# Optimization experiments

Measured on AMD Instinct MI355X. Metric: run time of the kernel, lower is better.

Reference implementation:

```python
"""Two-layer bidirectional hybrid encoder trunk (interleaved token mixers + PEER channel mixer).

Layer i uses token mixer (i mod 2): mixer 0 = short gated convolution (LFM2 style),
mixer 1 = windowed grouped-query attention (+-128 tokens) with per-head sink logit and a
shared T5 relative-position bias. Every layer is followed by a product-key expert
retrieval channel mixer (PEER). Pre-RMSNorm, plain residual adds, final RMSNorm.

Input  x: (BATCH, SEQ, D_MODEL) float32
Output  : (BATCH, SEQ, D_MODEL)
"""
import math
import jax, jax.numpy as jnp
from jax import lax

D_MODEL = 1024
BATCH = 2
SEQ = 8192
DEPTH = 2

N_MIXERS = 2
N_CONV_LAYERS = (DEPTH + N_MIXERS - 1) // N_MIXERS
N_ATTN_LAYERS = DEPTH // N_MIXERS
CONV_WIDTH = 3
N_HEADS = 16
N_KV_HEADS = 4
HEAD_DIM = D_MODEL // N_HEADS
GROUP = N_HEADS // N_KV_HEADS
WINDOW = 128
BLOCK = 128
NEG_INF = -1e30
N_BUCKETS = 32
MAX_DISTANCE = 128
PEER_HEADS = 8
N_KEYS = 128
N_EXPERTS = N_KEYS * N_KEYS
PEER_TOPK = 16
QUERY_DIM = 256
SUB_DIM = QUERY_DIM // 2
PEER_CHUNK = 128
RMS_EPS = 1e-6


def _rmsnorm(x, g):
    xf = x.astype(jnp.float32)
    y = xf * lax.rsqrt(jnp.mean(xf * xf, axis=-1, keepdims=True) + RMS_EPS)
    return (y * g.astype(jnp.float32)).astype(x.dtype)


def _short_conv_mixer(x, w_in, w_conv, w_out):
    gate_b, gate_c, h = jnp.split(x @ w_in, 3, axis=-1)
    y = lax.conv_general_dilated(
        gate_c * h, w_conv[:, None, :].astype(h.dtype),
        window_strides=(1,), padding=((CONV_WIDTH // 2, CONV_WIDTH // 2),),
        dimension_numbers=("NWC", "WIO", "NWC"), feature_group_count=D_MODEL)
    return (gate_b * y) @ w_out


def _t5_bucket(rel):
    half = N_BUCKETS // 2
    max_exact = half // 2
    ret = jnp.where(rel > 0, half, 0)
    n = jnp.abs(rel)
    nf = jnp.maximum(n, 1).astype(jnp.float32)
    large = max_exact + (jnp.log(nf / max_exact) / math.log(MAX_DISTANCE / max_exact)
                         * (half - max_exact)).astype(jnp.int32)
    large = jnp.minimum(large, half - 1)
    return ret + jnp.where(n < max_exact, n, large)


def _windowed_gqa(x, w_qkv, sink, w_o, rel_bias):
    bsz, s, _ = x.shape
    nb = s // BLOCK
    qkv = x @ w_qkv
    q = qkv[..., :N_HEADS * HEAD_DIM].reshape(bsz, nb, BLOCK, N_KV_HEADS, GROUP, HEAD_DIM)
    k = qkv[..., N_HEADS * HEAD_DIM:(N_HEADS + N_KV_HEADS) * HEAD_DIM].reshape(bsz, s, N_KV_HEADS, HEAD_DIM)
    v = qkv[..., (N_HEADS + N_KV_HEADS) * HEAD_DIM:].reshape(bsz, s, N_KV_HEADS, HEAD_DIM)

    def band(t):
        tp = jnp.pad(t, ((0, 0), (BLOCK, BLOCK), (0, 0), (0, 0)))
        tb = tp.reshape(bsz, nb + 2, BLOCK, N_KV_HEADS, HEAD_DIM)
        return jnp.concatenate([tb[:, :-2], tb[:, 1:-1], tb[:, 2:]], axis=2)

    kw, vw = band(k), band(v)
    scores = jnp.einsum("bnqhgd,bnkhd->bnhgqk", q, kw).astype(jnp.float32) / math.sqrt(HEAD_DIM)

    qi = jnp.arange(BLOCK)[:, None]
    kj = jnp.arange(3 * BLOCK)[None, :]
    rel = kj - BLOCK - qi
    bias = rel_bias[_t5_bucket(rel)].astype(jnp.float32)
    bias = jnp.transpose(bias, (2, 0, 1)).reshape(N_KV_HEADS, GROUP, BLOCK, 3 * BLOCK)
    kpos = jnp.arange(nb)[:, None] * BLOCK - BLOCK + jnp.arange(3 * BLOCK)[None, :]
    valid = (jnp.abs(rel) <= WINDOW)[None] & ((kpos >= 0) & (kpos < s))[:, None, :]
    logits = jnp.where(valid[None, :, None, None], scores + bias, NEG_INF)

    sink_logit = jnp.broadcast_to(sink.astype(jnp.float32).reshape(N_KV_HEADS, GROUP, 1, 1),
                                  logits.shape[:-1] + (1,))
    probs = jax.nn.softmax(jnp.concatenate([logits, sink_logit], axis=-1), axis=-1)[..., :-1]
    out = jnp.einsum("bnhgqk,bnkhd->bnqhgd", probs.astype(vw.dtype), vw)
    return out.reshape(bsz, s, N_HEADS * HEAD_DIM) @ w_o


def _peer(xn, w_q, subkeys, u_tab, v_tab):
    bsz, s, d = xn.shape
    t = xn.reshape(-1, d)
    n_tok = t.shape[0]
    q = (t @ w_q).reshape(n_tok, PEER_HEADS, 2, SUB_DIM)
    sc = jnp.einsum("thpd,hpnd->thpn", q, subkeys).astype(jnp.float32)
    sv, si = lax.top_k(sc, PEER_TOPK)
    cand = (sv[:, :, 0, :, None] + sv[:, :, 1, None, :]).reshape(n_tok, PEER_HEADS, PEER_TOPK * PEER_TOPK)
    cidx = (si[:, :, 0, :, None] * N_KEYS + si[:, :, 1, None, :]).reshape(n_tok, PEER_HEADS, PEER_TOPK * PEER_TOPK)
    top_v, pos = lax.top_k(cand, PEER_TOPK)
    idx = jnp.take_along_axis(cidx, pos, axis=-1)
    g = jax.nn.softmax(top_v, axis=-1)

    n_chunks = n_tok // PEER_CHUNK
    n_sel = PEER_HEADS * PEER_TOPK

    def expert_block(args):
        xc, ic, gc = args
        u = jnp.take(u_tab, ic, axis=0)
        h = jnp.einsum("cd,ced->ce", xc, u)
        a = gc.astype(xc.dtype) * jax.nn.gelu(h, approximate=False)
        return jnp.einsum("ce,ced->cd", a, jnp.take(v_tab, ic, axis=0))

    out = lax.map(expert_block, (t.reshape(n_chunks, PEER_CHUNK, d),
                                 idx.reshape(n_chunks, PEER_CHUNK, n_sel),
                                 g.reshape(n_chunks, PEER_CHUNK, n_sel)))
    return out.reshape(bsz, s, d)


def setup_inputs(seed: int = 0) -> dict:
    key = jax.random.key(seed)
    ks = jax.random.split(key, 20)
    D = D_MODEL
    nrm = lambda k, shape, scale: jax.random.normal(k, shape, jnp.float32) * scale
    qkv_cols = (N_HEADS + 2 * N_KV_HEADS) * HEAD_DIM
    return {
        "x": nrm(ks[0], (BATCH, SEQ, D), 1.0),
        "conv_norm_g": 1.0 + nrm(ks[1], (N_CONV_LAYERS, D), 0.02),
        "conv_w_in": nrm(ks[2], (N_CONV_LAYERS, D, 3 * D), D ** -0.5),
        "conv_w": nrm(ks[3], (N_CONV_LAYERS, CONV_WIDTH, D), CONV_WIDTH ** -0.5),
        "conv_w_out": nrm(ks[4], (N_CONV_LAYERS, D, D), D ** -0.5),
        "attn_norm_g": 1.0 + nrm(ks[5], (N_ATTN_LAYERS, D), 0.02),
        "attn_w_qkv": nrm(ks[6], (N_ATTN_LAYERS, D, qkv_cols), D ** -0.5),
        "attn_sink": nrm(ks[7], (N_ATTN_LAYERS, N_HEADS), 0.5),
        "attn_w_o": nrm(ks[8], (N_ATTN_LAYERS, N_HEADS * HEAD_DIM, D), (N_HEADS * HEAD_DIM) ** -0.5),
        "rel_bias": nrm(ks[9], (N_BUCKETS, N_HEADS), 0.1),
        "ffn_norm_g": 1.0 + nrm(ks[10], (DEPTH, D), 0.02),
        "peer_w_q": nrm(ks[11], (DEPTH, D, PEER_HEADS * QUERY_DIM), D ** -0.5),
        "peer_subkeys": nrm(ks[12], (DEPTH, PEER_HEADS, 2, N_KEYS, SUB_DIM), SUB_DIM ** -0.5),
        "peer_u": nrm(ks[13], (DEPTH, N_EXPERTS, D), D ** -0.5),
        "peer_v": nrm(ks[14], (DEPTH, N_EXPERTS, D), D ** -0.5),
        "final_norm_g": 1.0 + nrm(ks[15], (D,), 0.02),
    }


def reference(x, conv_norm_g, conv_w_in, conv_w, conv_w_out, attn_norm_g, attn_w_qkv,
              attn_sink, attn_w_o, rel_bias, ffn_norm_g, peer_w_q, peer_subkeys,
              peer_u, peer_v, final_norm_g):
    for i in range(DEPTH):
        j = i // N_MIXERS
        if i % N_MIXERS == 0:
            x = x + _short_conv_mixer(_rmsnorm(x, conv_norm_g[j]), conv_w_in[j], conv_w[j], conv_w_out[j])
        else:
            x = x + _windowed_gqa(_rmsnorm(x, attn_norm_g[j]), attn_w_qkv[j], attn_sink[j],
                                  attn_w_o[j], rel_bias)
        x = x + _peer(_rmsnorm(x, ffn_norm_g[i]), peer_w_q[i], peer_subkeys[i], peer_u[i], peer_v[i])
    return _rmsnorm(x, final_norm_g)
```

## Files before the change

### kernel.hip

```cpp
#include <hip/hip_runtime.h>
#include <cstdio>
#include <cstdint>
namespace pg8 {
#define PG8_LAS __attribute__((address_space(3)))
typedef unsigned short bf16_t;
typedef short bf16x8 __attribute__((ext_vector_type(8)));
typedef float f32x4 __attribute__((ext_vector_type(4)));
typedef unsigned u32x4 __attribute__((ext_vector_type(4)));
constexpr int BM = 256, BK = 64, HALF = 128, HTB = HALF * BK * 2  , STAGE_BYTES = 8 * HTB, NXCD = 8, WGM = 8;

__host__ __device__ __forceinline__ int lds_byte(int r, int c) { const int st = (r >> 4) * 2 + (c >> 5), rr = r & 15, cc = c & 31, ob = rr * 64 + cc * 2; return st * 1024 + (ob ^ (((ob >> 9) & 1) << 5)); }
__host__ __device__ __forceinline__ void stage_rc(int b, int& R, int& C) { const int st = b / 1024, sb = b % 1024, swz = sb ^ (((sb >> 9) & 1) << 5); R = (st >> 1) * 16 + swz / 64; C = (st & 1) * 32 + (swz % 64) / 2; }
__host__ __device__ __forceinline__ int perm32(int rho) { const int n = rho >> 4, i = rho & 15; return 8 * (i >> 2) + 4 * n + (i & 3); }

struct Unit { int pm, pn; };
struct Gemm { const bf16_t* A; const bf16_t* Bt; int M, N, K; };

struct StaticOrder {
    int nM, nN, nwg, G, c;
    __host__ __device__ void init(int M, int N, int G_, int c_) { nM = M / BM; nN = N / BM; nwg = nM * nN; G = G_; c = c_; }
    __host__ __device__ bool next(int i, Unit& u) const {
        const long L = (long)i * G + c; if (L >= nwg) return false;
        int wgid = (int)L; { const int q = nwg / NXCD, r = nwg % NXCD, xcd = wgid % NXCD, off = wgid / NXCD; wgid = (xcd < r ? xcd * (q + 1) : r * (q + 1) + (xcd - r) * q) + off; }
        const int nig = WGM * nN, gid = wgid / nig, fm = gid * WGM, gsz = (nM - fm) < WGM ? (nM - fm) : WGM;
// ... 6 lines not shown
__device__ __forceinline__ unsigned cvt_pk_bf16(float lo, float hi) { unsigned r; asm volatile("v_cvt_pk_bf16_f32 %0, %1, %2" : "=v"(r) : "v"(lo), "v"(hi)); return r; }
typedef unsigned u32x2 __attribute__((ext_vector_type(2)));
__device__ __forceinline__ float row_rstd(const float* ss, int row) {
    const f32x4* p = (const f32x4*)(ss + (size_t)row * 16);
    const f32x4 a = p[0], b = p[1], c = p[2], d = p[3];
    const float s = (((a[0] + a[1]) + (a[2] + a[3])) + ((b[0] + b[1]) + (b[2] + b[3]))) + (((c[0] + c[1]) + (c[2] + c[3])) + ((d[0] + d[1]) + (d[2] + d[3])));
    return __builtin_amdgcn_rsqf(s * (1.0f / 1024.0f) + 1e-6f);
}
struct EpiBf16RS {
    static constexpr bool PERM = true, AFTER_DRAIN = false;
    bf16_t* O0; int ld0; int nt0; bf16_t* O1; bf16_t* O2; int ld1; const float* ss;
    __device__ __forceinline__ void operator()(const f32x4 (&acc)[2][2][4][2], const Unit& u, int wr, int wc, int fr, int fq) const {
        bf16_t* base; int ld, colt;
        if (u.pn < nt0) { base = O0; ld = ld0; colt = u.pn * BM; } else if (u.pn == nt0) { base = O1; ld = ld1; colt = 0; } else { base = O2; ld = ld1; colt = (u.pn - nt0 - 1) * BM; }
        const int row0 = u.pm * BM + wr * 64 + fr, col0 = colt + wc * 32 + 8 * fq;
#pragma unroll
        for (int ai = 0; ai < 2; ++ai)
#pragma unroll
            for (int m = 0; m < 4; ++m) { const int row = row0 + ai * HALF + m * 16; const float rs = row_rstd(ss, row); bf16_t* rowp = base + (size_t)row * ld + col0;
#pragma unroll
                for (int bj = 0; bj < 2; ++bj) { const f32x4 v0 = acc[ai][bj][m][0] * rs, v1 = acc[ai][bj][m][1] * rs;
                    u32x4 w; w.x = cvt_pk_bf16(v0[0], v0[1]); w.y = cvt_pk_bf16(v0[2], v0[3]); w.z = cvt_pk_bf16(v1[0], v1[1]); w.w = cvt_pk_bf16(v1[2], v1[3]);
                    *(u32x4*)(rowp + bj * HALF) = w; } }
    }
};
template <bool BASEF32> struct EpiResid {
    static constexpr bool PERM = true, AFTER_DRAIN = false;
    const float* basef; bf16_t* xb; float* ss;
    __device__ __forceinline__ void operator()(const f32x4 (&acc)[2][2][4][2], const Unit& u, int wr, int wc, int fr, int fq) const {
        const int row0 = u.pm * BM + wr * 64 + fr, col0 = u.pn * BM + wc * 32 + 8 * fq;
#pragma unroll
        for (int ai = 0; ai < 2; ++ai)
#pragma unroll
            for (int m = 0; m < 4; ++m) { const int row = row0 + ai * HALF + m * 16; float sq = 0.f;
#pragma unroll
                for (int bj = 0; bj < 2; ++bj) { const size_t off = (size_t)row * 1024 + col0 + bj * HALF;
                    f32x4 b0, b1;
                    if (BASEF32) { b0 = *(const f32x4*)(basef + off); b1 = *(const f32x4*)(basef + off + 4); }
                    else { const u32x4 w = *(const u32x4*)(xb + off);
                        b0 = (f32x4){__uint_as_float(w.x << 16), __uint_as_float(w.x & 0xffff0000u), __uint_as_float(w.y << 16), __uint_as_float(w.y & 0xffff0000u)};
                        b1 = (f32x4){__uint_as_float(w.z << 16), __uint_as_float(w.z & 0xffff0000u), __uint_as_float(w.w << 16), __uint_as_float(w.w & 0xffff0000u)}; }
                    const f32x4 o0 = b0 + acc[ai][bj][m][0], o1 = b1 + acc[ai][bj][m][1];
                    sq += ((o0[0] * o0[0] + o0[1] * o0[1]) + (o0[2] * o0[2] + o0[3] * o0[3])) + ((o1[0] * o1[0] + o1[1] * o1[1]) + (o1[2] * o1[2] + o1[3] * o1[3]));
                    u32x4 w; w.x = cvt_pk_bf16(o0[0], o0[1]); w.y = cvt_pk_bf16(o0[2], o0[3]); w.z = cvt_pk_bf16(o1[0], o1[1]); w.w = cvt_pk_bf16(o1[2], o1[3]);
                    *(u32x4*)(xb + off) = w; }
                sq += __shfl_xor(sq, 16); sq += __shfl_xor(sq, 32);
// ... 219 lines not shown
        unsigned nloc = b.st[0], nx = b.st[1];
        if (nloc == 0u) { xcd_barrier_complete(bar, b.x, nloc, nx); b.st[0] = nloc; b.st[1] = nx; }
        const unsigned old = xb_add(&bar[XB_XSUB(b.x)], 1u);
        const unsigned gen = old / nloc;
        if (old + 1u == (gen + 1u) * nloc) {
            __builtin_amdgcn_fence(__ATOMIC_RELEASE, "agent");
            asm volatile("s_waitcnt vmcnt(0)" ::: "memory");
            const unsigned og = xb_add(&bar[XB_TOP], 1u);
            const unsigned tg = og / nx;
            if (og + 1u == (tg + 1u) * nx) xb_add(&bar[XB_TOPGEN], 1u);
            else XB_SPIN(xb_ld(&bar[XB_TOPGEN]) == tg, bar);
            __builtin_amdgcn_fence(__ATOMIC_ACQUIRE, "agent");
            xb_add(&bar[XB_XGEN(b.x)], 1u);
            asm volatile("s_waitcnt vmcnt(0)" ::: "memory");
        } else {
            XB_SPIN(xb_ld(&bar[XB_XGEN(b.x)]) == gen, bar);
            __builtin_amdgcn_fence(__ATOMIC_ACQUIRE, "agent");
            asm volatile("s_waitcnt vmcnt(0)" ::: "memory");
        }
    }
    __syncthreads();
}

DI void p0_transpose_item(const float* W, int K, int N, bf16* WT, LAS float* scr, int item, int lane, const float* gain, int nscaled, float cscale) {
    const int nblk = N / 32, kb = item / nblk, nb = item % nblk, k0 = 64 * kb, n0 = 32 * nb;
    float tv[32];
#pragma unroll
    for (int i = 0; i < 32; ++i) tv[i] = W[(size_t)(k0 + 2 * i + (lane >> 5)) * N + n0 + (lane & 31)];
#pragma unroll
    for (int i = 0; i < 32; ++i) { const int kk = 2 * i + (lane >> 5); float v = tv[i]; if (gain) v *= gain[k0 + kk]; scr[kk * 33 + (lane & 31)] = v; }
    LDS_WAIT();
    const int c = lane & 7;
#pragma unroll
    for (int j = 0; j < 4; ++j) { const int n = (lane >> 3) + 8 * j; const LAS float* s = scr + (8 * c) * 33 + n; const float cs = (n0 + n < nscaled) ? cscale : 1.f;
        v4u o; o.x = pk2(s[0 * 33] * cs, s[1 * 33] * cs); o.y = pk2(s[2 * 33] * cs, s[3 * 33] * cs); o.z = pk2(s[4 * 33] * cs, s[5 * 33] * cs); o.w = pk2(s[6 * 33] * cs, s[7 * 33] * cs);
        *(v4u*)(WT + (size_t)(n0 + n) * K + k0 + 8 * c) = o; }
    LDS_WAIT();
}
DI void table_blocks(const float* pu, const float* pv, const float* ffn_g, unsigned char* U8, unsigned char* V8, size_t b0, size_t b1, size_t w, size_t nw, int lane) {
    constexpr size_t NB = (size_t)2 * NEXP * D / 2048;
    for (size_t blk = b0 + w; blk < b1; blk += nw) { const bool isv = blk >= NB; const size_t bb = isv ? blk - NB : blk; const int layer = (int)(bb / (NB / 2));
        const float* src = (isv ? pv : pu) + bb * 2048; unsigned char* dst = (isv ? V8 : U8) + bb * 2048;
        f32x4 v[8];
#pragma unroll
        for (int j = 0; j < 8; ++j) v[j] = __builtin_nontemporal_load((const f32x4*)(src + 256 * j) + lane);
#pragma unroll
        for (int j = 0; j < 8; ++j) { unsigned wd;
            if (isv) { const f32x4 t = v[j] * 1024.0f; int wi = __builtin_amdgcn_cvt_pk_fp8_f32(t[0], t[1], 0, false); wi = __builtin_amdgcn_cvt_pk_fp8_f32(t[2], t[3], wi, true); wd = (unsigned)wi; }
            else { const f32x4 g = *((const f32x4*)(ffn_g + layer * D + 256 * (j & 3)) + lane); const f32x4 t = v[j] * g * 512.0f; wd = 0u;
#pragma unroll
                for (int e = 0; e < 4; ++e) { const int qi = (int)__builtin_rintf(fminf(fmaxf(t[e], -127.f), 127.f)); wd |= ((unsigned)qi & 0xffu) << (8 * e); } }
            *((unsigned*)(dst + 256 * j) + lane) = wd; } }
}
struct P0Args { const float *x, *conv_g, *w_in, *w_out, *attn_g, *w_qkv, *w_o, *ffn_g, *w_pq, *subk, *pu, *pv;
                bf16 *WinT, *WoutT, *WqkvT, *WoT, *WpqT, *SKb; unsigned char *U8, *V8; bf16* XB; float* SS0; };
DI void p0_prologue(const P0Args& a, LAS unsigned char* lds, int vcu, int G, int wave, int lane, int tid) {
    LAS float* scr = (LAS float*)(lds + wave * 16384);
    const int gw = vcu * NWAVES + wave, NGW = G * NWAVES;
    constexpr int I_IN = 16 * (NIN / 32), I_OUT = 16 * (D / 32), I_QKV = 16 * (NQKV / 32), I_O = I_OUT;
    constexpr int NITEMS = I_IN + I_OUT + I_QKV + I_O;
    for (int it = gw; it < NITEMS; it += NGW) {
        int r = it;
        if (r < I_IN) { p0_transpose_item(a.w_in, D, NIN, a.WinT, scr, r, lane, a.conv_g, 0, 1.f); continue; } r -= I_IN;
        if (r < I_OUT) { p0_transpose_item(a.w_out, D, D, a.WoutT, scr, r, lane, nullptr, 0, 1.f); continue; } r -= I_OUT;
        if (r < I_QKV) { p0_transpose_item(a.w_qkv, D, NQKV, a.WqkvT, scr, r, lane, a.attn_g, 1024, QSCALE); continue; } r -= I_QKV;
        p0_transpose_item(a.w_o, D, D, a.WoT, scr, r, lane, nullptr, 0, 1.f);
    }
    { const int fr = lane & 15, fq = lane >> 4;
      for (int task = gw; task < 2 * 16 * 8 * 16; task += NGW) { const int kc = task & 15, nt = (task >> 4) & 7, hp = (task >> 7) & 15, l = task >> 11;
        const float* skp = a.subk + ((size_t)(l * 16 + hp) * 128 + nt * 16 + fr) * 128 + fq * 8;
        bf16x8 bfr[4];
#pragma unroll
        for (int ks = 0; ks < 4; ++ks) { const f32x4 v0 = *(const f32x4*)(skp + ks * 32), v1 = *(const f32x4*)(skp + ks * 32 + 4);
            v4u w; w.x = pk2(v0[0], v0[1]); w.y = pk2(v0[2], v0[3]); w.z = pk2(v1[0], v1[1]); w.w = pk2(v1[2], v1[3]); bfr[ks] = __builtin_bit_cast(bf16x8, w); }
#pragma unroll 1
        for (int kt = 0; kt < 4; ++kt) { const int k0 = kc * 64 + kt * 16;
            const float* wp = a.w_pq + ((size_t)l * D + k0 + fr) * NPQ + hp * 128 + fq * 8;
            f32x4 acc = {0.f, 0.f, 0.f, 0.f};
#pragma unroll
            for (int ks = 0; ks < 4; ++ks) { const f32x4 v0 = *(const f32x4*)(wp + ks * 32), v1 = *(const f32x4*)(wp + ks * 32 + 4);
                v4u w; w.x = pk2(v0[0], v0[1]); w.y = pk2(v0[2], v0[3]); w.z = pk2(v1[0], v1[1]); w.w = pk2(v1[2], v1[3]);
                acc = __builtin_amdgcn_mfma_f32_16x16x32_bf16(__builtin_bit_cast(bf16x8, w), bfr[ks], acc, 0, 0, 0); }
            const f32x4 g = *(const f32x4*)(a.ffn_g + l * D + k0 + 4 * fq); acc = acc * g;
            v2u o; o.x = pk2(acc[0], acc[1]); o.y = pk2(acc[2], acc[3]);
            *(v2u*)(a.WpqT + ((size_t)l * NPQ + hp * 128 + nt * 16 + fr) * D + k0 + 4 * fq) = o; } } }
    const size_t gt = (size_t)vcu * (NWAVES * 64) + tid, NGT = (size_t)G * NWAVES * 64;
// ... 2 lines not shown
      table_blocks(a.pu, a.pv, a.ffn_g, a.U8, a.V8, NB, 2 * NB, (size_t)gw, (size_t)NGW, lane);
      if (G != 256) table_blocks(a.pu, a.pv, a.ffn_g, a.U8, a.V8, NB / 2, NB, (size_t)gw, (size_t)NGW, lane); }
    for (int m0 = 2 * gw; m0 < T; m0 += 2 * NGW) {
        f32x4 v[2][4]; float s2[2];
#pragma unroll
        for (int r = 0; r < 2; ++r)
#pragma unroll
            for (int j = 0; j < 4; ++j) v[r][j] = *((const f32x4*)(a.x + (size_t)(m0 + r) * D) + lane + 64 * j);
#pragma unroll
        for (int r = 0; r < 2; ++r) { float s = 0.f;
#pragma unroll
            for (int j = 0; j < 4; ++j) s += (v[r][j][0] * v[r][j][0] + v[r][j][1] * v[r][j][1]) + (v[r][j][2] * v[r][j][2] + v[r][j][3] * v[r][j][3]);
            s2[r] = wave_sum(s); }
#pragma unroll
        for (int r = 0; r < 2; ++r) { const int m = m0 + r;
            v2u* o8 = (v2u*)(a.XB + (size_t)m * D) + lane;
#pragma unroll
            for (int j = 0; j < 4; ++j) { v2u w; w.x = pk2(v[r][j][0], v[r][j][1]); w.y = pk2(v[r][j][2], v[r][j][3]); o8[64 * j] = w; }
            if (lane < 4) { f32x4 z = {0.f, 0.f, 0.f, 0.f}; ((f32x4*)(a.SS0 + (size_t)(2 * T + m) * 16))[lane] = z; ((f32x4*)(a.SS0 + (size_t)(4 * T + m) * 16))[lane] = z;
                if (lane == 0) z[0] = s2[r]; ((f32x4*)(a.SS0 + (size_t)m * 16))[lane] = z; } }
    }
}

DI void conv_gate_phase(const bf16* G1, const float* cw, bf16* Y, int vcu, int G, int tid) {
    const size_t gt = (size_t)vcu * (NWAVES * 64) + tid, NGT = (size_t)G * NWAVES * 64;
    for (size_t c = gt; c < (size_t)T * (D / 8); c += NGT) {
        const int t = (int)(c / (D / 8)), d0 = (int)(c % (D / 8)) * 8, ts = t % SEQ;
        const v4u gb = *(const v4u*)(G1 + (size_t)t * NIN + d0);
        float acc[8];
#pragma unroll
        for (int i = 0; i < 8; ++i) acc[i] = 0.f;
#pragma unroll
        for (int w = 0; w < 3; ++w) { const int tt = ts + w - 1;
            if (tt >= 0 && tt < SEQ) {
                const v4u gc = *(const v4u*)(G1 + (size_t)(t + w - 1) * NIN + D + d0), hh = *(const v4u*)(G1 + (size_t)(t + w - 1) * NIN + 2 * D + d0);
                const f32x4 w0 = *(const f32x4*)(cw + w * D + d0), w1 = *(const f32x4*)(cw + w * D + d0 + 4);
                acc[0] += w0[0] * (bf_lo(gc.x) * bf_lo(hh.x)); acc[1] += w0[1] * (bf_hi(gc.x) * bf_hi(hh.x));
                acc[2] += w0[2] * (bf_lo(gc.y) * bf_lo(hh.y)); acc[3] += w0[3] * (bf_hi(gc.y) * bf_hi(hh.y));
                acc[4] += w1[0] * (bf_lo(gc.z) * bf_lo(hh.z)); acc[5] += w1[1] * (bf_hi(gc.z) * bf_hi(hh.z));
                acc[6] += w1[2] * (bf_lo(gc.w) * bf_lo(hh.w)); acc[7] += w1[3] * (bf_hi(gc.w) * bf_hi(hh.w)); } }
        v4u o; o.x = pk2(acc[0] * bf_lo(gb.x), acc[1] * bf_hi(gb.x)); o.y = pk2(acc[2] * bf_lo(gb.y), acc[3] * bf_hi(gb.y));
        o.z = pk2(acc[4] * bf_lo(gb.z), acc[5] * bf_hi(gb.z)); o.w = pk2(acc[6] * bf_lo(gb.w), acc[7] * bf_hi(gb.w));
        *(v4u*)(Y + (size_t)t * D + d0) = o;
    }
}

template <int CTRL> DI unsigned dppu(unsigned v) { return (unsigned)__builtin_amdgcn_update_dpp(0, (int)v, CTRL, 0xf, 0xf, false); }
DI unsigned umax(unsigned a, unsigned b) { return a > b ? a : b; }
DI unsigned umin(unsigned a, unsigned b) { return a < b ? a : b; }
DI unsigned rowmax_u(unsigned v) { v = umax(v, dppu<0x128>(v)); v = umax(v, dppu<0x124>(v)); v = umax(v, dppu<0x122>(v)); v = umax(v, dppu<0x121>(v)); return v; }
DI float rowsum_f(float v) { v += __uint_as_float(dppu<0x128>(__float_as_uint(v))); v += __uint_as_float(dppu<0x124>(__float_as_uint(v))); v += __uint_as_float(dppu<0x122>(__float_as_uint(v))); v += __uint_as_float(dppu<0x121>(__float_as_uint(v))); return v; }
DI unsigned f2key(float f) { const unsigned u = __float_as_uint(f); return u ^ ((unsigned)((int)u >> 31) | 0x80000000u); }
DI float key2f(unsigned k) { const unsigned u = (k & 0x80000000u) ? (k ^ 0x80000000u) : ~k; return __uint_as_float(u); }
DI unsigned cand_ij(int c) {
    unsigned i, j;
    if (c < 16) { i = 0; j = c; } else if (c < 24) { i = 1; j = c - 16; } else if (c < 29) { i = 2; j = c - 24; } else if (c < 33) { i = 3; j = c - 29; }
    else if (c < 36) { i = 4; j = c - 33; } else if (c < 38) { i = 5; j = c - 36; } else if (c < 40) { i = 6; j = c - 38; } else if (c < 42) { i = 7; j = c - 40; }
    else { i = 8 + (c - 42); j = 0; }
    return (i & 15u) | (j << 4);
}
#define CE_DESC(a, b) do { const unsigned _hi = umax(a, b), _lo = umin(a, b); a = _hi; b = _lo; } while (0)
DI void topk_group(const LAS float* SC, int srow0, int t0, int h, unsigned short* IDX, float* GATE, const LAS unsigned char* TAB, int lane) {
    const int fr = lane & 15, fq = lane >> 4;
// ... 116 lines not shown
DI float dot8(v4u x, v4u u, float acc) {
    acc += bf_lo(x.x) * bf_lo(u.x); acc += bf_hi(x.x) * bf_hi(u.x); acc += bf_lo(x.y) * bf_lo(u.y); acc += bf_hi(x.y) * bf_hi(u.y);
    acc += bf_lo(x.z) * bf_lo(u.z); acc += bf_hi(x.z) * bf_hi(u.z); acc += bf_lo(x.w) * bf_lo(u.w); acc += bf_hi(x.w) * bf_hi(u.w);
    return acc;
}
DI void fma8(float* acc, float a, v4u v) {
    acc[0] += a * bf_lo(v.x); acc[1] += a * bf_hi(v.x); acc[2] += a * bf_lo(v.y); acc[3] += a * bf_hi(v.y);
    acc[4] += a * bf_lo(v.z); acc[5] += a * bf_hi(v.z); acc[6] += a * bf_lo(v.w); acc[7] += a * bf_hi(v.w);
}
DI f32x2 fp8lo(unsigned w) { return __builtin_amdgcn_cvt_pk_f32_fp8((int)w, false); }
DI f32x2 fp8hi(unsigned w) { return __builtin_amdgcn_cvt_pk_f32_fp8((int)w, true); }

template <int CTRL> DI float dppf(float v) { return __uint_as_float(dppu<CTRL>(__float_as_uint(v))); }
constexpr int XG = 8, XNG = T / XG;
DI unsigned wave_ticket(unsigned* head, int lane) {
    unsigned v = 0u; if (lane == 0) v = __hip_atomic_fetch_add(head, 1u, __ATOMIC_RELAXED, __HIP_MEMORY_SCOPE_AGENT);
    return (unsigned)__builtin_amdgcn_readfirstlane((int)v);
}
struct USmall { int i0, i1; v4u xa, xb; };
DI void u_small(USmall& S, const unsigned short* IDX, const bf16* XB, int t, int s, int lane) {
    S.i0 = IDX[(size_t)t * 128 + lane]; S.i1 = IDX[(size_t)t * 128 + 64 + lane];
    const v4u* xr = (const v4u*)(XB + (size_t)t * D + 128 * s + 16 * (lane & 7)); S.xa = xr[0]; S.xb = xr[1];
}
DI void u_token(USmall& SC, const v4u (&GC)[16], const USmall& SN, v4u (&GN)[16], const unsigned char* U8s, const unsigned short* IDX, const bf16* XB, float* HPs, int t, int t2, int s, int lane) {
    const int g = lane >> 3, k = lane & 7;
    const v4u xa = SC.xa, xb = SC.xb;
    float xv[16];
    xv[0] = bf_lo(xa.x); xv[1] = bf_hi(xa.x); xv[2] = bf_lo(xa.y); xv[3] = bf_hi(xa.y); xv[4] = bf_lo(xa.z); xv[5] = bf_hi(xa.z); xv[6] = bf_lo(xa.w); xv[7] = bf_hi(xa.w);
    xv[8] = bf_lo(xb.x); xv[9] = bf_hi(xb.x); xv[10] = bf_lo(xb.y); xv[11] = bf_hi(xb.y); xv[12] = bf_lo(xb.z); xv[13] = bf_hi(xb.z); xv[14] = bf_lo(xb.w); xv[15] = bf_hi(xb.w);
    float am = 0.f;
#pragma unroll
    for (int i = 0; i < 16; ++i) am = fmaxf(am, __builtin_fabsf(xv[i]));
    am = fmaxf(am, dppf<0xB1>(am)); am = fmaxf(am, dppf<0x4E>(am)); am = fmaxf(am, dppf<0x141>(am));
    am = fmaxf(am, 1e-20f);
    const float qs = 127.0f / am, dq = am * (1.0f / (127.0f * 512.0f));
    unsigned xq[4];
#pragma unroll
    for (int q = 0; q < 4; ++q) { unsigned w = 0u;
#pragma unroll
        for (int e = 0; e < 4; ++e) { const int qi = (int)__builtin_rintf(xv[4 * q + e] * qs); w |= ((unsigned)qi & 0xffu) << (8 * e); }
        xq[q] = w; }
    u_small(SC, IDX, XB, t2, s, lane);
    int p[16];
#pragma unroll
    for (int i = 0; i < 16; ++i) {
        const unsigned idx = (unsigned)__builtin_amdgcn_ds_bpermute((8 * g + (i & 7)) * 4, i < 8 ? SN.i0 : SN.i1);
        GN[i] = *(const v4u*)(U8s + (idx * 1024u + 16u * (unsigned)k));
        int a0 = __builtin_amdgcn_sdot4((int)xq[0], (int)GC[i][0], 0, false), a1 = __builtin_amdgcn_sdot4((int)xq[1], (int)GC[i][1], 0, false);
        a0 = __builtin_amdgcn_sdot4((int)xq[2], (int)GC[i][2], a0, false); a1 = __builtin_amdgcn_sdot4((int)xq[3], (int)GC[i][3], a1, false);
        p[i] = a0 + a1;
        __builtin_amdgcn_sched_barrier(0); }
    const bool h4 = k >= 4, h2 = k & 2, h1 = k & 1;
    int q8[8], q4[4], q2[2];
#pragma unroll
    for (int j = 0; j < 8; ++j) { const int keep = h4 ? p[8 + j] : p[j], send = h4 ? p[j] : p[8 + j]; q8[j] = keep + (int)dppu<0x141>((unsigned)send); }
#pragma unroll
    for (int j = 0; j < 4; ++j) { const int keep = h2 ? q8[4 + j] : q8[j], send = h2 ? q8[j] : q8[4 + j]; q4[j] = keep + (int)dppu<0x4E>((unsigned)send); }
#pragma unroll
    for (int j = 0; j < 2; ++j) { const int keep = h1 ? q4[2 + j] : q4[j], send = h1 ? q4[j] : q4[2 + j]; q2[j] = keep + (int)dppu<0xB1>((unsigned)send); }
    *(f32x2*)(HPs + (size_t)t * 128 + (h4 ? 64 : 0) + 8 * g + 2 * (k & 3)) = (f32x2){(float)q2[0] * dq, (float)q2[1] * dq};
}
DI float wave_sum_dpp63(float v) {
    v += dppf<0xB1>(v); v += dppf<0x4E>(v); v += dppf<0x141>(v); v += dppf<0x140>(v);
    v += __uint_as_float((unsigned)__builtin_amdgcn_update_dpp(0, (int)__float_as_uint(v), 0x142, 0xa, 0xf, false));
    v += __uint_as_float((unsigned)__builtin_amdgcn_update_dpp(0, (int)__float_as_uint(v), 0x143, 0xc, 0xf, false));
    return v;
}
struct VSmall { int i0, i1; float a0, a1; unsigned xo; };
DI void v_small(VSmall& S, const unsigned short* IDX, const float* A, const bf16* XB, int t, int s, int lane) {
    S.i0 = IDX[(size_t)t * 128 + lane]; S.i1 = IDX[(size_t)t * 128 + 64 + lane]; S.a0 = A[(size_t)t * 128 + lane]; S.a1 = A[(size_t)t * 128 + 64 + lane];
    S.xo = *(const unsigned*)(XB + (size_t)t * D + 128 * s + 2 * lane);
}
template <bool FINAL>
DI void v_token(VSmall& SC, const v4u (&GC)[16], const VSmall& SN, v4u (&GN)[16], const unsigned char* V8s, const unsigned short* IDX, const float* A, float* xf, bf16* XB, float* ss_out,
                int t, int t2, int s, int lane) {
    const int g = lane >> 3, k = lane & 7;
    const bool b3 = lane & 8, b4 = lane & 16, b5 = lane & 32;
    float av[16];
#pragma unroll
    for (int i = 0; i < 16; ++i) av[i] = __uint_as_float((unsigned)__builtin_amdgcn_ds_bpermute((8 * g + (i & 7)) * 4, (int)__float_as_uint(i < 8 ? SC.a0 : SC.a1)));
    f32x2 o = {bf_lo(SC.xo), bf_hi(SC.xo)};
    v_small(SC, IDX, A, XB, t2, s, lane);
    f32x2 acc[8];
#pragma unroll
    for (int i = 0; i < 8; ++i) acc[i] = (f32x2){0.f, 0.f};
#pragma unroll
    for (int i = 0; i < 16; ++i) {
        const unsigned idx = (unsigned)__builtin_amdgcn_ds_bpermute((8 * g + (i & 7)) * 4, i < 8 ? SN.i0 : SN.i1);
        GN[i] = *(const v4u*)(V8s + (idx * 1024u + 16u * (unsigned)k));
        const f32x2 a2 = {av[i], av[i]};
#pragma unroll
        for (int q = 0; q < 4; ++q) { acc[2 * q] = __builtin_elementwise_fma(a2, fp8lo(GC[i][q]), acc[2 * q]); acc[2 * q + 1] = __builtin_elementwise_fma(a2, fp8hi(GC[i][q]), acc[2 * q + 1]); }
        __builtin_amdgcn_sched_barrier(0); }
    float v[16];
#pragma unroll
    for (int i = 0; i < 8; ++i) { v[2 * i] = acc[i].x; v[2 * i + 1] = acc[i].y; }
    float v8[8], v4[4], v2[2];
#pragma unroll
    for (int j = 0; j < 8; ++j) { const float keep = b3 ? v[8 + j] : v[j], send = b3 ? v[j] : v[8 + j]; v8[j] = keep + dppf<0x128>(send); }
#pragma unroll
    for (int j = 0; j < 4; ++j) { const float keep = b4 ? v8[4 + j] : v8[j], send = b4 ? v8[j] : v8[4 + j]; v4[j] = keep + __shfl_xor(send, 16); }
#pragma unroll
    for (int j = 0; j < 2; ++j) { const float keep = b5 ? v4[2 + j] : v4[j], send = b5 ? v4[j] : v4[2 + j]; v2[j] = keep + __shfl_xor(send, 32); }
    const int tl = (8 * k + (b3 ? 4 : 0) + (b4 ? 2 : 0) + (b5 ? 1 : 0)) * 4;
    const float s0 = __uint_as_float((unsigned)__builtin_amdgcn_ds_permute(tl, (int)__float_as_uint(v2[0]))), s1 = __uint_as_float((unsigned)__builtin_amdgcn_ds_permute(tl, (int)__float_as_uint(v2[1])));
    const int col = 128 * s + 2 * lane;
    o.x += s0; o.y += s1;
    *(unsigned*)(XB + (size_t)t * D + col) = pk2(o.x, o.y);
    const float sq = wave_sum_dpp63(o.x * o.x + o.y * o.y);
    if (lane == 63) ss_out[(size_t)t * 16 + s] = sq;
}
template <int PASS, bool FINAL>
DI void sliced_pass(const unsigned char* TAB, const unsigned short* IDX, const bf16* XBc, bf16* XBw, float* HP, const float* A, float* xf, float* ss_out,
                    unsigned* heads, unsigned* census, volatile LAS unsigned* slot, int wave, int lane, int tid) {
    const int own = (int)(xb_xcc_id() & 7u);
    __syncthreads();
    if (tid == 0) { unsigned all = 1u;
#pragma unroll 1
        for (int q = 0; q < 8; ++q) { const unsigned n = xb_ld(census + XB_XCNT(q)) + xb_ld(census + XB_XCNT(q + 8)); all &= (n > 0u) ? 1u : 0u; }
        slot[1] = all; }
    __syncthreads();
    const int nds = slot[1] ? 1 : 8;
#pragma unroll 1
    for (int ds = 0; ds < nds; ++ds) { const int s = (own + ds) & 7;
        unsigned* head = heads + 64 * s; const unsigned char* Ts = TAB + 128 * s; float* HPs = HP + (size_t)s * T * 128;
        unsigned tk = wave_ticket(head, lane);
        if (tk >= (unsigned)XNG) continue;
        unsigned nxt = wave_ticket(head, lane);
#define TOK_AT(dj) ((j + (dj) < XG) ? (int)tk * XG + j + (dj) : (nxt < (unsigned)XNG ? (int)nxt * XG + j + (dj) - XG : (int)tk * XG + XG - 1))
        int j = 0;
        if (PASS == 0) {
            USmall S0, S1; v4u G0[16], G1[16];
            u_small(S0, IDX, XBc, (int)tk * XG, s, lane); u_small(S1, IDX, XBc, (int)tk * XG + 1, s, lane);
            { const int g = lane >> 3, k = lane & 7;
#pragma unroll
              for (int i = 0; i < 16; ++i) { const unsigned idx = (unsigned)__builtin_amdgcn_ds_bpermute((8 * g + (i & 7)) * 4, i < 8 ? S0.i0 : S0.i1); G0[i] = *(const v4u*)(Ts + (idx * 1024u + 16u * (unsigned)k)); } }
            for (;;) {
#pragma unroll 1
                for (j = 0; j < XG; j += 2) {
                    u_token(S0, G0, S1, G1, Ts, IDX, XBc, HPs, (int)tk * XG + j, TOK_AT(2), s, lane);
                    { const int jj = j; j = jj + 1; const int t3 = TOK_AT(2); j = jj; u_token(S1, G1, S0, G0, Ts, IDX, XBc, HPs, (int)tk * XG + j + 1, t3, s, lane); } }
                if (nxt >= (unsigned)XNG) break; tk = nxt; nxt = wave_ticket(head, lane); }
        } else {
            VSmall S0, S1; v4u G0[16], G1[16];
            v_small(S0, IDX, A, XBw, (int)tk * XG, s, lane); v_small(S1, IDX, A, XBw, (int)tk * XG + 1, s, lane);
            { const int g = lane >> 3, k = lane & 7;
#pragma unroll
              for (int i = 0; i < 16; ++i) { const unsigned idx = (unsigned)__builtin_amdgcn_ds_bpermute((8 * g + (i & 7)) * 4, i < 8 ? S0.i0 : S0.i1); G0[i] = *(const v4u*)(Ts + (idx * 1024u + 16u * (unsigned)k)); } }
            for (;;) {
#pragma unroll 1
                for (j = 0; j < XG; j += 2) {
                    v_token<FINAL>(S0, G0, S1, G1, Ts, IDX, A, xf, XBw, ss_out, (int)tk * XG + j, TOK_AT(2), s, lane);
                    { const int jj = j; j = jj + 1; const int t3 = TOK_AT(2); j = jj; v_token<FINAL>(S1, G1, S0, G0, Ts, IDX, A, xf, XBw, ss_out, (int)tk * XG + j + 1, t3, s, lane); } }
                if (nxt >= (unsigned)XNG) break; tk = nxt; nxt = wave_ticket(head, lane); }
        }
#undef TOK_AT
    }
}
DI void reduce_phase(const float* HP, const float* GATE, const float* ss_in, float* A, int vcu, int G, int tid) {
    const size_t gt = (size_t)vcu * (NWAVES * 64) + tid, NGT = (size_t)G * NWAVES * 64;
    for (size_t c = gt; c < (size_t)T * 128; c += NGT) { float h = 0.f;
#pragma unroll
        for (int s = 0; s < 8; ++s) h += HP[(size_t)s * T * 128 + c];
        h *= pg8::row_rstd(ss_in, (int)(c >> 7));
        A[c] = (1.0f / 1024.0f) * GATE[c] * (0.5f * h * (1.f + erff(h * 0.70710678118654752f))); }
}
DI void final_phase(const float* ss, const bf16* XB, float* outp, const float* fin_g, int vcu, int G, int wave, int lane) {
    for (int m0 = 2 * (vcu * NWAVES + wave); m0 < T; m0 += 2 * G * NWAVES) {
        v4u v[2][2]; float rf[2];
#pragma unroll
        for (int r = 0; r < 2; ++r) { rf[r] = pg8::row_rstd(ss, m0 + r);
#pragma unroll
            for (int j = 0; j < 2; ++j) v[r][j] = *((const v4u*)(XB + (size_t)(m0 + r) * D) + lane + 64 * j); }
#pragma unroll
        for (int r = 0; r < 2; ++r)
#pragma unroll
            for (int j = 0; j < 2; ++j) { const f32x4 g0 = *((const f32x4*)(fin_g + 512 * j) + 2 * lane), g1 = *((const f32x4*)(fin_g + 512 * j) + 2 * lane + 1); const v4u w = v[r][j];
                float* o = outp + (size_t)(m0 + r) * D + 512 * j + 8 * lane;
                *(f32x4*)o = (f32x4){bf_lo(w.x), bf_hi(w.x), bf_lo(w.y), bf_hi(w.y)} * rf[r] * g0; *(f32x4*)(o + 4) = (f32x4){bf_lo(w.z), bf_hi(w.z), bf_lo(w.w), bf_hi(w.w)} * rf[r] * g1; } }
}

DI int t5_bucket(int rel) {
    const int n = rel < 0 ? -rel : rel; int b;
    if (n < 8) b = n; else if (n < 12) b = 8; else if (n < 16) b = 9; else if (n < 23) b = 10; else if (n < 32) b = 11; else if (n < 46) b = 12; else if (n < 64) b = 13; else if (n < 91) b = 14; else b = 15;
    return b + (rel > 0 ? 16 : 0);
}
DI int crow(int reg, int h) { return (reg & 3) + 8 * (reg >> 2) + 4 * h; }
constexpr int AT_KL = 0, AT_KSTR = 144, AT_VT = 384 * AT_KSTR  , AT_VSTR = 776, AT_BT = AT_VT + 64 * AT_VSTR  , AT_END = AT_BT + 4 * 512 * 4;
// ... 82 lines not shown
#pragma unroll
            for (int dt = 0; dt < 2; ++dt)
#pragma unroll
                for (int gq = 0; gq < 4; ++gq) { v2u w; w.x = pk2(o[qt][dt][4 * gq] * inv, o[qt][dt][4 * gq + 1] * inv); w.y = pk2(o[qt][dt][4 * gq + 2] * inv, o[qt][dt][4 * gq + 3] * inv);
                    *(v2u*)(op + 32 * dt + 8 * gq) = w; }
        }
    }
}

struct Args { const float* in[16]; float* out; unsigned char* ws; int ph_lo, ph_hi; };
__global__ void __launch_bounds__(NWAVES * 64, 2) fwd_kernel(Args args) {
    extern __shared__ __attribute__((aligned(16))) unsigned char lds_raw[];
    LAS unsigned char* lds = (LAS unsigned char*)lds_raw;
    volatile LAS unsigned* MISC = (volatile LAS unsigned*)(lds + MISC_OFF);
    const int tid = threadIdx.x, lane = tid & 63, wave = __builtin_amdgcn_readfirstlane(tid >> 6);
    const int G = gridDim.x; const int bx = blockIdx.x; const int vcu = (G % 8 == 0) ? (bx % 8) * (G / 8) + bx / 8 : bx;
    unsigned char* ws = args.ws;
    unsigned* ctl = (unsigned*)(ws + WS_CTL);
    const float* x = args.in[0]; const float* conv_g = args.in[1]; const float* w_in = args.in[2]; const float* conv_w = args.in[3]; const float* w_out = args.in[4];
    const float* attn_g = args.in[5]; const float* w_qkv = args.in[6]; const float* sink = args.in[7]; const float* w_o = args.in[8]; const float* rel_bias = args.in[9];
    const float* ffn_g = args.in[10]; const float* w_pq = args.in[11]; const float* subk = args.in[12]; const float* pu = args.in[13]; const float* pv = args.in[14]; const float* fin_g = args.in[15];
    float* out = args.out;
    bf16* WinT = (bf16*)(ws + WS_WIN); bf16* WoutT = (bf16*)(ws + WS_WOUT); bf16* WqkvT = (bf16*)(ws + WS_WQKV); bf16* WoT = (bf16*)(ws + WS_WO); bf16* WpqT = (bf16*)(ws + WS_WPQ); bf16* SKb = (bf16*)(ws + WS_SK);
    float* SS = (float*)(ws + WS_SS); unsigned short* IDX = (unsigned short*)(ws + WS_IDX); float* HP = (float*)(ws + WS_HP); float* AA = (float*)(ws + WS_A); float* GATE = (float*)(ws + WS_GATE);
    bf16* XB = (bf16*)(ws + WS_XB); bf16* Y = (bf16*)(ws + WS_Y); unsigned char* U8 = ws + WS_U; unsigned char* V8 = ws + WS_V;
    bf16* G1 = (bf16*)(ws + WS_G1); bf16* PQ = (bf16*)(ws + WS_PQ); bf16* Qb = (bf16*)(ws + WS_Q); bf16* Kb = (bf16*)(ws + WS_K); bf16* VVb = (bf16*)(ws + WS_VV); bf16* AO = (bf16*)(ws + WS_AO);
    float* SS0 = SS; float* SS1 = SS + (size_t)T * 16; float* SS2 = SS + (size_t)2 * T * 16; float* SS3 = SS + (size_t)3 * T * 16; float* SS4 = SS + (size_t)4 * T * 16;

    for (int u = tid; u < (LDS_BYTES - LDSCTL_OFF) / 4; u += NWAVES * 64) ((LAS unsigned*)(lds + LDSCTL_OFF))[u] = 0u;
    __syncthreads();
    XcdBarrier bar; bar.bar = ctl + CW_BAR; bar.x = 0; bar.st = nullptr;
    if (!MK_PER_PHASE) bar = xcd_barrier_post(ctl + CW_BAR, MISC + 8);
    const int lo = args.ph_lo, hi = args.ph_hi;
#define IN(k) (lo <= (k) && (k) < hi)
#define SEAM(k) do { if (IN(k) && IN((k) + 1)) xcd_barrier(bar); } while (0)

    if (IN(0)) REPS(0) {
        P0Args a{x, conv_g, w_in, w_out, attn_g, w_qkv, w_o, ffn_g, w_pq, subk, pu, pv, WinT, WoutT, WqkvT, WoT, WpqT, SKb, U8, V8, XB, SS0};
        p0_prologue(a, lds, vcu, G, wave, lane, tid);
    }
    SEAM(0);
    if (IN(1)) REPS(1) {
        pg8::Gemm g{XB, WinT, T, NIN, D}; pg8::StaticOrder S; S.init(T, NIN, G, bx);
        pg8::EpiBf16RS E{G1, NIN, NIN / 256, nullptr, nullptr, 0, SS0};
        pg8::gemm_phase<pg8::EpiBf16RS, pg8::StaticOrder, true, true>(lds, g, S, E);
    }
    SEAM(1);
    if (IN(2)) REPS(2) conv_gate_phase(G1, conv_w, Y, vcu, G, tid);
    SEAM(2);
    if (IN(3)) REPS(3) {
        pg8::Gemm g{Y, WoutT, T, D, D}; pg8::StaticOrder S; S.init(T, D, G, bx);
        pg8::EpiResid<true> E{x, XB, SS1};
        pg8::gemm_phase<pg8::EpiResid<true>, pg8::StaticOrder, true, true>(lds, g, S, E);
    }
    SEAM(3);
    if (IN(4)) {
        pg8::Gemm g{XB, WpqT, T, NPQ, D}; pg8::StaticOrder S; S.init(T, NPQ, G, bx); EpiRoute E{SS1, IDX, GATE}; pg8::Unit uu;
        for (int i = 0; S.next(i, uu); ++i) { OneUnit O{uu}; pg8::gemm_phase<EpiRoute, OneUnit, false, true>(lds, g, O, E); }
    }
    SEAM(4);
    if (IN(6)) sliced_pass<0, false>(U8, IDX, XB, XB, HP, AA, out, SS2, ctl + CW_WQ + 64 * 0, ctl + CW_BAR, MISC + 12, wave, lane, tid);
    SEAM(6);
    if (IN(7)) reduce_phase(HP, GATE, SS1, AA, vcu, G, tid);
    SEAM(7);
    if (IN(8)) sliced_pass<1, false>(V8, IDX, XB, XB, HP, AA, out, SS2, ctl + CW_WQ + 64 * 8, ctl + CW_BAR, MISC + 12, wave, lane, tid);
    SEAM(8);
    if (IN(9)) REPS(9) {
        pg8::Gemm g{XB, WqkvT, T, NQKV, D}; pg8::StaticOrder S; S.init(T, NQKV, G, bx);
        pg8::EpiBf16RS E{Qb, D, 4, Kb, VVb, 256, SS2};
        pg8::gemm_phase<pg8::EpiBf16RS, pg8::StaticOrder, true, true>(lds, g, S, E);
        if (G == 256 && bx >= 128) { constexpr size_t NB = (size_t)2 * NEXP * D / 2048; table_blocks(pu, pv, ffn_g, U8, V8, NB / 2, NB, (size_t)((bx - 128) * NWAVES + wave), (size_t)128 * NWAVES, lane); }
// ... 49 lines not shown
```

Before: 1.325 ms.

## Fuse conv gate product into in-projection epilogue and store PEER partials in bf16

The in-projection weight rows are remapped so that each 256-column output tile holds matching gate_c and h slices. The GEMM epilogue can then multiply them and write one bf16 product array instead of two, and the conv-gate phase reads a single product stream plus gate_b. Separately, the PEER per-slice partial sums (HP) and the activation array (A) are stored as bf16 instead of fp32, which halves that traffic in the sliced and reduce passes. The bf16 storage adds rounding to the partial sums and activations.

Measured after the change: 1.291 ms. -2.6%, faster.

```diff
diff --git a/kernel.hip b/kernel.hip
--- a/kernel.hip
+++ b/kernel.hip
@@ -52,6 +52,25 @@
                 for (int bj = 0; bj < 2; ++bj) { const f32x4 v0 = acc[ai][bj][m][0] * rs, v1 = acc[ai][bj][m][1] * rs;
                     u32x4 w; w.x = cvt_pk_bf16(v0[0], v0[1]); w.y = cvt_pk_bf16(v0[2], v0[3]); w.z = cvt_pk_bf16(v1[0], v1[1]); w.w = cvt_pk_bf16(v1[2], v1[3]);
                     *(u32x4*)(rowp + bj * HALF) = w; } }
+    }
+};
+struct EpiConvIn {
+    static constexpr bool PERM = true, AFTER_DRAIN = false;
+    bf16_t* P; bf16_t* GB; const float* ss;
+    __device__ __forceinline__ void operator()(const f32x4 (&acc)[2][2][4][2], const Unit& u, int wr, int wc, int fr, int fq) const {
+        const int row0 = u.pm * BM + wr * 64 + fr;
+#pragma unroll
+        for (int ai = 0; ai < 2; ++ai)
+#pragma unroll
+            for (int m = 0; m < 4; ++m) { const int row = row0 + ai * HALF + m * 16; const float rs = row_rstd(ss, row);
+                if (u.pn < 8) { const float r2 = rs * rs; const f32x4 v0 = acc[ai][0][m][0] * acc[ai][1][m][0] * r2, v1 = acc[ai][0][m][1] * acc[ai][1][m][1] * r2;
+                    u32x4 w; w.x = cvt_pk_bf16(v0[0], v0[1]); w.y = cvt_pk_bf16(v0[2], v0[3]); w.z = cvt_pk_bf16(v1[0], v1[1]); w.w = cvt_pk_bf16(v1[2], v1[3]);
+                    *(u32x4*)(P + (size_t)row * 1024 + u.pn * 128 + wc * 32 + 8 * fq) = w;
+                } else {
+#pragma unroll
+                    for (int bj = 0; bj < 2; ++bj) { const f32x4 v0 = acc[ai][bj][m][0] * rs, v1 = acc[ai][bj][m][1] * rs;
+                        u32x4 w; w.x = cvt_pk_bf16(v0[0], v0[1]); w.y = cvt_pk_bf16(v0[2], v0[3]); w.z = cvt_pk_bf16(v1[0], v1[1]); w.w = cvt_pk_bf16(v1[2], v1[3]);
+                        *(u32x4*)(GB + (size_t)row * 1024 + (u.pn - 8) * BM + bj * HALF + wc * 32 + 8 * fq) = w; } } }
     }
 };
 template <bool BASEF32> struct EpiResid {
@@ -317,6 +336,7 @@
     __syncthreads();
 }
 
+template <bool REMAP = false>
 DI void p0_transpose_item(const float* W, int K, int N, bf16* WT, LAS float* scr, int item, int lane, const float* gain, int nscaled, float cscale) {
     const int nblk = N / 32, kb = item / nblk, nb = item % nblk, k0 = 64 * kb, n0 = 32 * nb;
     float tv[32];
@@ -329,7 +349,8 @@
 #pragma unroll
     for (int j = 0; j < 4; ++j) { const int n = (lane >> 3) + 8 * j; const LAS float* s = scr + (8 * c) * 33 + n; const float cs = (n0 + n < nscaled) ? cscale : 1.f;
         v4u o; o.x = pk2(s[0 * 33] * cs, s[1 * 33] * cs); o.y = pk2(s[2 * 33] * cs, s[3 * 33] * cs); o.z = pk2(s[4 * 33] * cs, s[5 * 33] * cs); o.w = pk2(s[6 * 33] * cs, s[7 * 33] * cs);
-        *(v4u*)(WT + (size_t)(n0 + n) * K + k0 + 8 * c) = o; }
+        int drow = n0 + n; if (REMAP) { const int part = drow >> 10, d = drow & 1023; drow = part == 0 ? 2048 + d : 256 * (d >> 7) + (d & 127) + (part == 2 ? 128 : 0); }
+        *(v4u*)(WT + (size_t)drow * K + k0 + 8 * c) = o; }
     LDS_WAIT();
 }
 DI void table_blocks(const float* pu, const float* pv, const float* ffn_g, unsigned char* U8, unsigned char* V8, size_t b0, size_t b1, size_t w, size_t nw, int lane) {
@@ -356,7 +377,7 @@
     constexpr int NITEMS = I_IN + I_OUT + I_QKV + I_O;
     for (int it = gw; it < NITEMS; it += NGW) {
         int r = it;
-        if (r < I_IN) { p0_transpose_item(a.w_in, D, NIN, a.WinT, scr, r, lane, a.conv_g, 0, 1.f); continue; } r -= I_IN;
+        if (r < I_IN) { p0_transpose_item<true>(a.w_in, D, NIN, a.WinT, scr, r, lane, a.conv_g, 0, 1.f); continue; } r -= I_IN;
         if (r < I_OUT) { p0_transpose_item(a.w_out, D, D, a.WoutT, scr, r, lane, nullptr, 0, 1.f); continue; } r -= I_OUT;
         if (r < I_QKV) { p0_transpose_item(a.w_qkv, D, NQKV, a.WqkvT, scr, r, lane, a.attn_g, 1024, QSCALE); continue; } r -= I_QKV;
         p0_transpose_item(a.w_o, D, D, a.WoT, scr, r, lane, nullptr, 0, 1.f);
@@ -405,23 +426,21 @@
     }
 }
 
-DI void conv_gate_phase(const bf16* G1, const float* cw, bf16* Y, int vcu, int G, int tid) {
+DI void conv_gate_phase(const bf16* GB, const bf16* P, const float* cw, bf16* Y, int vcu, int G, int tid) {
     const size_t gt = (size_t)vcu * (NWAVES * 64) + tid, NGT = (size_t)G * NWAVES * 64;
     for (size_t c = gt; c < (size_t)T * (D / 8); c += NGT) {
         const int t = (int)(c / (D / 8)), d0 = (int)(c % (D / 8)) * 8, ts = t % SEQ;
-        const v4u gb = *(const v4u*)(G1 + (size_t)t * NIN + d0);
+        const v4u gb = *(const v4u*)(GB + (size_t)t * D + d0);
         float acc[8];
 #pragma unroll
         for (int i = 0; i < 8; ++i) acc[i] = 0.f;
 #pragma unroll
         for (int w = 0; w < 3; ++w) { const int tt = ts + w - 1;
             if (tt >= 0 && tt < SEQ) {
-                const v4u gc = *(const v4u*)(G1 + (size_t)(t + w - 1) * NIN + D + d0), hh = *(const v4u*)(G1 + (size_t)(t + w - 1) * NIN + 2 * D + d0);
+                const v4u pp = *(const v4u*)(P + (size_t)(t + w - 1) * D + d0);
                 const f32x4 w0 = *(const f32x4*)(cw + w * D + d0), w1 = *(const f32x4*)(cw + w * D + d0 + 4);
-                acc[0] += w0[0] * (bf_lo(gc.x) * bf_lo(hh.x)); acc[1] += w0[1] * (bf_hi(gc.x) * bf_hi(hh.x));
-                acc[2] += w0[2] * (bf_lo(gc.y) * bf_lo(hh.y)); acc[3] += w0[3] * (bf_hi(gc.y) * bf_hi(hh.y));
-                acc[4] += w1[0] * (bf_lo(gc.z) * bf_lo(hh.z)); acc[5] += w1[1] * (bf_hi(gc.z) * bf_hi(hh.z));
-                acc[6] += w1[2] * (bf_lo(gc.w) * bf_lo(hh.w)); acc[7] += w1[3] * (bf_hi(gc.w) * bf_hi(hh.w)); } }
+                acc[0] += w0[0] * bf_lo(pp.x); acc[1] += w0[1] * bf_hi(pp.x); acc[2] += w0[2] * bf_lo(pp.y); acc[3] += w0[3] * bf_hi(pp.y);
+                acc[4] += w1[0] * bf_lo(pp.z); acc[5] += w1[1] * bf_hi(pp.z); acc[6] += w1[2] * bf_lo(pp.w); acc[7] += w1[3] * bf_hi(pp.w); } }
         v4u o; o.x = pk2(acc[0] * bf_lo(gb.x), acc[1] * bf_hi(gb.x)); o.y = pk2(acc[2] * bf_lo(gb.y), acc[3] * bf_hi(gb.y));
         o.z = pk2(acc[4] * bf_lo(gb.z), acc[5] * bf_hi(gb.z)); o.w = pk2(acc[6] * bf_lo(gb.w), acc[7] * bf_hi(gb.w));
         *(v4u*)(Y + (size_t)t * D + d0) = o;
@@ -584,7 +603,7 @@
     S.i0 = IDX[(size_t)t * 128 + lane]; S.i1 = IDX[(size_t)t * 128 + 64 + lane];
     const v4u* xr = (const v4u*)(XB + (size_t)t * D + 128 * s + 16 * (lane & 7)); S.xa = xr[0]; S.xb = xr[1];
 }
-DI void u_token(USmall& SC, const v4u (&GC)[16], const USmall& SN, v4u (&GN)[16], const unsigned char* U8s, const unsigned short* IDX, const bf16* XB, float* HPs, int t, int t2, int s, int lane) {
+DI void u_token(USmall& SC, const v4u (&GC)[16], const USmall& SN, v4u (&GN)[16], const unsigned char* U8s, const unsigned short* IDX, const bf16* XB, bf16* HPs, int t, int t2, int s, int lane) {
     const int g = lane >> 3, k = lane & 7;
     const v4u xa = SC.xa, xb = SC.xb;
     float xv[16];
@@ -620,7 +639,7 @@
     for (int j = 0; j < 4; ++j) { const int keep = h2 ? q8[4 + j] : q8[j], send = h2 ? q8[j] : q8[4 + j]; q4[j] = keep + (int)dppu<0x4E>((unsigned)send); }
 #pragma unroll
     for (int j = 0; j < 2; ++j) { const int keep = h1 ? q4[2 + j] : q4[j], send = h1 ? q4[j] : q4[2 + j]; q2[j] = keep + (int)dppu<0xB1>((unsigned)send); }
-    *(f32x2*)(HPs + (size_t)t * 128 + (h4 ? 64 : 0) + 8 * g + 2 * (k & 3)) = (f32x2){(float)q2[0] * dq, (float)q2[1] * dq};
+    *(unsigned*)(HPs + (size_t)t * 128 + (h4 ? 64 : 0) + 8 * g + 2 * (k & 3)) = pk2((float)q2[0] * dq, (float)q2[1] * dq);
 }
 DI float wave_sum_dpp63(float v) {
     v += dppf<0xB1>(v); v += dppf<0x4E>(v); v += dppf<0x141>(v); v += dppf<0x140>(v);
@@ -629,12 +648,12 @@
     return v;
 }
 struct VSmall { int i0, i1; float a0, a1; unsigned xo; };
-DI void v_small(VSmall& S, const unsigned short* IDX, const float* A, const bf16* XB, int t, int s, int lane) {
-    S.i0 = IDX[(size_t)t * 128 + lane]; S.i1 = IDX[(size_t)t * 128 + 64 + lane]; S.a0 = A[(size_t)t * 128 + lane]; S.a1 = A[(size_t)t * 128 + 64 + lane];
+DI void v_small(VSmall& S, const unsigned short* IDX, const bf16* A, const bf16* XB, int t, int s, int lane) {
+    S.i0 = IDX[(size_t)t * 128 + lane]; S.i1 = IDX[(size_t)t * 128 + 64 + lane]; S.a0 = __uint_as_float((unsigned)A[(size_t)t * 128 + lane] << 16); S.a1 = __uint_as_float((unsigned)A[(size_t)t * 128 + 64 + lane] << 16);
     S.xo = *(const unsigned*)(XB + (size_t)t * D + 128 * s + 2 * lane);
 }
 template <bool FINAL>
-DI void v_token(VSmall& SC, const v4u (&GC)[16], const VSmall& SN, v4u (&GN)[16], const unsigned char* V8s, const unsigned short* IDX, const float* A, float* xf, bf16* XB, float* ss_out,
+DI void v_token(VSmall& SC, const v4u (&GC)[16], const VSmall& SN, v4u (&GN)[16], const unsigned char* V8s, const unsigned short* IDX, const bf16* A, float* xf, bf16* XB, float* ss_out,
                 int t, int t2, int s, int lane) {
     const int g = lane >> 3, k = lane & 7;
     const bool b3 = lane & 8, b4 = lane & 16, b5 = lane & 32;
@@ -673,7 +692,7 @@
     if (lane == 63) ss_out[(size_t)t * 16 + s] = sq;
 }
 template <int PASS, bool FINAL>
-DI void sliced_pass(const unsigned char* TAB, const unsigned short* IDX, const bf16* XBc, bf16* XBw, float* HP, const float* A, float* xf, float* ss_out,
+DI void sliced_pass(const unsigned char* TAB, const unsigned short* IDX, const bf16* XBc, bf16* XBw, bf16* HP, const bf16* A, float* xf, float* ss_out,
                     unsigned* heads, unsigned* census, volatile LAS unsigned* slot, int wave, int lane, int tid) {
     const int own = (int)(xb_xcc_id() & 7u);
     __syncthreads();
@@ -685,7 +704,7 @@
     const int nds = slot[1] ? 1 : 8;
 #pragma unroll 1
     for (int ds = 0; ds < nds; ++ds) { const int s = (own + ds) & 7;
-        unsigned* head = heads + 64 * s; const unsigned char* Ts = TAB + 128 * s; float* HPs = HP + (size_t)s * T * 128;
+        unsigned* head = heads + 64 * s; const unsigned char* Ts = TAB + 128 * s; bf16* HPs = HP + (size_t)s * T * 128;
         unsigned tk = wave_ticket(head, lane);
         if (tk >= (unsigned)XNG) continue;
         unsigned nxt = wave_ticket(head, lane);
@@ -719,13 +738,14 @@
 #undef TOK_AT
     }
 }
-DI void reduce_phase(const float* HP, const float* GATE, const float* ss_in, float* A, int vcu, int G, int tid) {
+DI void reduce_phase(const bf16* HP, const float* GATE, const float* ss_in, bf16* A, int vcu, int G, int tid) {
     const size_t gt = (size_t)vcu * (NWAVES * 64) + tid, NGT = (size_t)G * NWAVES * 64;
-    for (size_t c = gt; c < (size_t)T * 128; c += NGT) { float h = 0.f;
-#pragma unroll
-        for (int s = 0; s < 8; ++s) h += HP[(size_t)s * T * 128 + c];
-        h *= pg8::row_rstd(ss_in, (int)(c >> 7));
-        A[c] = (1.0f / 1024.0f) * GATE[c] * (0.5f * h * (1.f + erff(h * 0.70710678118654752f))); }
+    for (size_t c = gt; c < (size_t)T * 64; c += NGT) { float h0 = 0.f, h1 = 0.f;
+#pragma unroll
+        for (int s = 0; s < 8; ++s) { const unsigned w = *(const unsigned*)(HP + (size_t)s * T * 128 + 2 * c); h0 += bf_lo(w); h1 += bf_hi(w); }
+        const float rs = pg8::row_rstd(ss_in, (int)(c >> 6)); h0 *= rs; h1 *= rs;
+        const f32x2 g = *(const f32x2*)(GATE + 2 * c);
+        *(unsigned*)(A + 2 * c) = pk2((1.0f / 1024.0f) * g.x * (0.5f * h0 * (1.f + erff(h0 * 0.70710678118654752f))), (1.0f / 1024.0f) * g.y * (0.5f * h1 * (1.f + erff(h1 * 0.70710678118654752f)))); }
 }
 DI void final_phase(const float* ss, const bf16* XB, float* outp, const float* fin_g, int vcu, int G, int wave, int lane) {
     for (int m0 = 2 * (vcu * NWAVES + wave); m0 < T; m0 += 2 * G * NWAVES) {
@@ -854,7 +874,7 @@
     const float* ffn_g = args.in[10]; const float* w_pq = args.in[11]; const float* subk = args.in[12]; const float* pu = args.in[13]; const float* pv = args.in[14]; const float* fin_g = args.in[15];
     float* out = args.out;
     bf16* WinT = (bf16*)(ws + WS_WIN); bf16* WoutT = (bf16*)(ws + WS_WOUT); bf16* WqkvT = (bf16*)(ws + WS_WQKV); bf16* WoT = (bf16*)(ws + WS_WO); bf16* WpqT = (bf16*)(ws + WS_WPQ); bf16* SKb = (bf16*)(ws + WS_SK);
-    float* SS = (float*)(ws + WS_SS); unsigned short* IDX = (unsigned short*)(ws + WS_IDX); float* HP = (float*)(ws + WS_HP); float* AA = (float*)(ws + WS_A); float* GATE = (float*)(ws + WS_GATE);
+    float* SS = (float*)(ws + WS_SS); unsigned short* IDX = (unsigned short*)(ws + WS_IDX); bf16* HP = (bf16*)(ws + WS_HP); bf16* AA = (bf16*)(ws + WS_A); float* GATE = (float*)(ws + WS_GATE);
     bf16* XB = (bf16*)(ws + WS_XB); bf16* Y = (bf16*)(ws + WS_Y); unsigned char* U8 = ws + WS_U; unsigned char* V8 = ws + WS_V;
     bf16* G1 = (bf16*)(ws + WS_G1); bf16* PQ = (bf16*)(ws + WS_PQ); bf16* Qb = (bf16*)(ws + WS_Q); bf16* Kb = (bf16*)(ws + WS_K); bf16* VVb = (bf16*)(ws + WS_VV); bf16* AO = (bf16*)(ws + WS_AO);
     float* SS0 = SS; float* SS1 = SS + (size_t)T * 16; float* SS2 = SS + (size_t)2 * T * 16; float* SS3 = SS + (size_t)3 * T * 16; float* SS4 = SS + (size_t)4 * T * 16;
@@ -874,11 +894,11 @@
     SEAM(0);
     if (IN(1)) REPS(1) {
         pg8::Gemm g{XB, WinT, T, NIN, D}; pg8::StaticOrder S; S.init(T, NIN, G, bx);
-        pg8::EpiBf16RS E{G1, NIN, NIN / 256, nullptr, nullptr, 0, SS0};
-        pg8::gemm_phase<pg8::EpiBf16RS, pg8::StaticOrder, true, true>(lds, g, S, E);
+        pg8::EpiConvIn E{G1 + (size_t)T * D, G1, SS0};
+        pg8::gemm_phase<pg8::EpiConvIn, pg8::StaticOrder, true, true>(lds, g, S, E);
     }
     SEAM(1);
-    if (IN(2)) REPS(2) conv_gate_phase(G1, conv_w, Y, vcu, G, tid);
+    if (IN(2)) REPS(2) conv_gate_phase(G1, G1 + (size_t)T * D, conv_w, Y, vcu, G, tid);
     SEAM(2);
     if (IN(3)) REPS(3) {
         pg8::Gemm g{Y, WoutT, T, D, D}; pg8::StaticOrder S; S.init(T, D, G, bx);
```
